# Kernel tuning notes

Measured on AMD Instinct MI355X. Metric: run time of the kernel, lower is better.

## Reference

```python
"""Two layers of a hybrid streaming encoder trunk (Griffin-style parallel gated merge of a
short gated-convolution mixer and a multi-scale causal pooling mixer, sandwich RMSNorm,
squared-ReLU MLP), run for two request groups that share the same weights.

Inputs:
  x_prompt   (BATCH, SEQ, D_MODEL)          first SEQ frames of BATCH new streams (positions 0..SEQ-1)
  x_sample   (DEC_BATCH, DEC_SEQ, D_MODEL)  next frames of DEC_BATCH running streams (positions PAST_LEN..)
  cache_conv (DEPTH, DEC_BATCH, CONV_W-1, D_CONV)    last 2 conv-input rows (C * v) per layer
  cache_pool (DEPTH, DEC_BATCH, POOL_HIST, D_POOL)   last 15 pooling-input rows per layer
  weights stacked with a leading DEPTH axis.
Outputs (tuple):
  y_prompt          (BATCH, SEQ, D_MODEL)
  y_sample          (DEC_BATCH, DEC_SEQ, D_MODEL)
  conv_state_prompt (DEPTH, BATCH, CONV_W-1, D_CONV)
  pool_state_prompt (DEPTH, BATCH, POOL_HIST, D_POOL)
  conv_state_sample (DEPTH, DEC_BATCH, CONV_W-1, D_CONV)
  pool_state_sample (DEPTH, DEC_BATCH, POOL_HIST, D_POOL)
"""
import jax, jax.numpy as jnp
from jax import lax

D_MODEL = 1024
BATCH = 1
SEQ = 16384
DEPTH = 2
DEC_BATCH = 8
DEC_SEQ = 16
PAST_LEN = 2048

D_CONV = D_MODEL
CONV_W = 3
D_POOL = D_MODEL
POOL_WINDOWS = (2, 4, 8, 16)
N_POOL_GROUPS = len(POOL_WINDOWS)
POOL_GROUP = D_POOL // N_POOL_GROUPS
POOL_HIST = max(POOL_WINDOWS) - 1
N_BRANCH = 2
D_FF = 4 * D_MODEL
D_IN = 3 * D_CONV + D_POOL + N_BRANCH * D_MODEL
EPS = 1e-6


def rms_norm(x, g):
    xf = x.astype(jnp.float32)
    y = xf * lax.rsqrt(jnp.mean(xf * xf, axis=-1, keepdims=True) + EPS)
    return (y * g.astype(jnp.float32)).astype(x.dtype)


def short_conv_branch(b, c, v, conv_state, conv_w):
    z = c * v
    zp = jnp.concatenate([conv_state.astype(z.dtype), z], axis=1)
    T = z.shape[1]
    y = conv_w[0] * zp[:, 0:T]
    for k in range(1, CONV_W):
        y = y + conv_w[k] * zp[:, k:k + T]
    return b * y, zp[:, -(CONV_W - 1):]


def pool_branch(p, pool_state, start, pool_w, pool_scale):
    T = p.shape[1]
    pp = jnp.concatenate([pool_state.astype(p.dtype), p], axis=1)
    ppf = pp.astype(jnp.float32)
    cs = jnp.pad(lax.cumsum(ppf, axis=1), ((0, 0), (1, 0), (0, 0)))
    pos = start + jnp.arange(T, dtype=jnp.int32)
    cur = ppf[:, POOL_HIST:]
    outs = []
    for gi, w in enumerate(POOL_WINDOWS):
        sl = slice(gi * POOL_GROUP, (gi + 1) * POOL_GROUP)
        hi = cs[:, POOL_HIST + 1:POOL_HIST + 1 + T, sl]
        lo = cs[:, POOL_HIST + 1 - w:POOL_HIST + 1 - w + T, sl]
        cnt = jnp.minimum(pos + 1, w).astype(jnp.float32)[None, :, None]
        outs.append((hi - lo) / cnt - cur[..., sl])
    d = jnp.stack(outs, axis=2).astype(p.dtype)
    y = jnp.einsum('btgc,gce->btge', d, pool_w).reshape(p.shape[0], T, D_POOL)
    return y * pool_scale, pp[:, -POOL_HIST:]


def trunk_layer(x, conv_state, pool_state, start, w_in, b_gate, conv_w, w_conv_out,
                pool_w, pool_scale, w_pool_out, w_o, g_mix_pre, g_mix_post,
                w_up, w_down, g_ffn_pre, g_ffn_post):
    h = rms_norm(x, g_mix_pre)
    proj = h @ w_in
    b, c, v, p, gates = jnp.split(
        proj, [D_CONV, 2 * D_CONV, 3 * D_CONV, 3 * D_CONV + D_POOL], axis=-1)
    gates = jax.nn.sigmoid(gates + b_gate)
    g_a, g_b = jnp.split(gates, N_BRANCH, axis=-1)
    ya, new_conv = short_conv_branch(b, c, v, conv_state, conv_w)
    yb, new_pool = pool_branch(p, pool_state, start, pool_w, pool_scale)
    merged = g_a * (ya @ w_conv_out) + g_b * (yb @ w_pool_out)
    x = x + rms_norm(merged @ w_o, g_mix_post)
    h = rms_norm(x, g_ffn_pre)
    f = jnp.square(jax.nn.relu(h @ w_up)) @ w_down
    x = x + rms_norm(f, g_ffn_post)
    return x, new_conv, new_pool


def run_trunk(x, conv_states, pool_states, start, w_in, b_gate, conv_w, w_conv_out,
              pool_w, pool_scale, w_pool_out, w_o, g_mix_pre, g_mix_post,
              w_up, w_down, g_ffn_pre, g_ffn_post):
    new_convs, new_pools = [], []
    for l in range(DEPTH):
        x, nc, npl = trunk_layer(
            x, conv_states[l], pool_states[l], start, w_in[l], b_gate[l], conv_w[l],
            w_conv_out[l], pool_w[l], pool_scale[l], w_pool_out[l], w_o[l],
            g_mix_pre[l], g_mix_post[l], w_up[l], w_down[l], g_ffn_pre[l], g_ffn_post[l])
        new_convs.append(nc)
        new_pools.append(npl)
    return x, jnp.stack(new_convs, axis=0), jnp.stack(new_pools, axis=0)


def setup_inputs(seed: int = 0) -> dict:
    key = jax.random.key(seed)
    ks = jax.random.split(key, 20)
    n = jax.random.normal
    f32 = jnp.float32
    return {
        "x_prompt": n(ks[0], (BATCH, SEQ, D_MODEL), f32),
        "x_sample": n(ks[1], (DEC_BATCH, DEC_SEQ, D_MODEL), f32),
        "cache_conv": n(ks[2], (DEPTH, DEC_BATCH, CONV_W - 1, D_CONV), f32),
        "cache_pool": n(ks[3], (DEPTH, DEC_BATCH, POOL_HIST, D_POOL), f32),
        "w_in": n(ks[4], (DEPTH, D_MODEL, D_IN), f32) * D_MODEL ** -0.5,
        "b_gate": n(ks[5], (DEPTH, N_BRANCH * D_MODEL), f32) * 0.1,
        "conv_w": n(ks[6], (DEPTH, CONV_W, D_CONV), f32) * CONV_W ** -0.5,
        "w_conv_out": n(ks[7], (DEPTH, D_CONV, D_MODEL), f32) * D_CONV ** -0.5,
        "pool_w": n(ks[8], (DEPTH, N_POOL_GROUPS, POOL_GROUP, POOL_GROUP), f32) * POOL_GROUP ** -0.5,
        "pool_scale": 1.0 + 0.1 * n(ks[9], (DEPTH, D_POOL), f32),
        "w_pool_out": n(ks[10], (DEPTH, D_POOL, D_MODEL), f32) * D_POOL ** -0.5,
        "w_o": n(ks[11], (DEPTH, D_MODEL, D_MODEL), f32) * D_MODEL ** -0.5,
        "g_mix_pre": 1.0 + 0.05 * n(ks[12], (DEPTH, D_MODEL), f32),
        "g_mix_post": 1.0 + 0.05 * n(ks[13], (DEPTH, D_MODEL), f32),
        "w_up": n(ks[14], (DEPTH, D_MODEL, D_FF), f32) * D_MODEL ** -0.5,
        "w_down": n(ks[15], (DEPTH, D_FF, D_MODEL), f32) * D_FF ** -0.5,
        "g_ffn_pre": 1.0 + 0.05 * n(ks[16], (DEPTH, D_MODEL), f32),
        "g_ffn_post": 1.0 + 0.05 * n(ks[17], (DEPTH, D_MODEL), f32),
    }


def reference(x_prompt, x_sample, cache_conv, cache_pool, w_in, b_gate, conv_w, w_conv_out,
              pool_w, pool_scale, w_pool_out, w_o, g_mix_pre, g_mix_post,
              w_up, w_down, g_ffn_pre, g_ffn_post):
    weights = (w_in, b_gate, conv_w, w_conv_out, pool_w, pool_scale, w_pool_out, w_o,
               g_mix_pre, g_mix_post, w_up, w_down, g_ffn_pre, g_ffn_post)
    zero_conv = jnp.zeros((DEPTH, x_prompt.shape[0], CONV_W - 1, D_CONV), x_prompt.dtype)
    zero_pool = jnp.zeros((DEPTH, x_prompt.shape[0], POOL_HIST, D_POOL), x_prompt.dtype)
    y_prompt, conv_state_prompt, pool_state_prompt = run_trunk(
        x_prompt, zero_conv, zero_pool, 0, *weights)
    y_sample, conv_state_sample, pool_state_sample = run_trunk(
        x_sample, cache_conv, cache_pool, PAST_LEN, *weights)
    return (y_prompt, y_sample, conv_state_prompt, pool_state_prompt,
            conv_state_sample, pool_state_sample)
```

## Files before the change

kernel.hip:

```cpp
#include <hip/hip_runtime.h>
#include <hip/hip_cooperative_groups.h>
#include <cstdio>
namespace cg = cooperative_groups;

#ifndef SKELETON
#define SKELETON 0
#endif
#ifndef STOP_AFTER
#define STOP_AFTER 99
#endif
#ifndef PROBE
#define PROBE 0
#endif
#ifndef USE_CG_ONLY
#define USE_CG_ONLY 0
#endif

#define LAS __attribute__((address_space(3)))
typedef unsigned short bf16_t;
typedef short bf16x8 __attribute__((ext_vector_type(8)));
typedef float f32x4 __attribute__((ext_vector_type(4)));
typedef unsigned u32x4 __attribute__((ext_vector_type(4)));
typedef unsigned u32x2 __attribute__((ext_vector_type(2)));

constexpr int D = 1024, DIN = 6144, DFF = 4096, NL = 2;
constexpr int MP = 16384, MS = 128, MTOT = MP + MS, MPAD = MP;
constexpr int SEQ_S = 16, NB_S = 8, PAST = 2048;
constexpr int BM = 256, BK = 64, HALF = 128, HTB = HALF * BK * 2, STAGE_BYTES = 8 * HTB, NXCD = 8, WGM = 8;
constexpr int LDS_BYTES = STAGE_BYTES + 64;
constexpr float EPS = 1e-6f;

constexpr size_t SLOT = (size_t)MPAD * 1024 * 2;
constexpr size_t WS_WIN = 6 * SLOT;
constexpr size_t WIN_BYTES = (size_t)DIN * D * 2;
constexpr size_t WL_WC = 0, WL_WP = 2097152, WL_WO = 4194304, WL_POOL = 6291456, WL_UP = 6815744, WL_DOWN = 15204352, WL_BYTES = 23592960;
constexpr size_t WS_WL = WS_WIN + WIN_BYTES;
constexpr size_t WS_BAR = WS_WL + NL * WL_BYTES;
constexpr size_t WS_SM = WS_BAR + 16384;
constexpr size_t SM_PROJ = 0, SM_M1 = 3145728, SM_YACC = 3670016, SM_FACC = 4194304, SM_HS = 4718592, SM_YAS = 4980736, SM_DDS = 5242880, SM_YBS = 5505024, SM_MRG = 5767168, SM_US = 6029312, SM_BYTES = 7077888;
constexpr size_t WS_END = WS_SM + SM_BYTES;

constexpr size_t O_Y = 0, O_CSP = (size_t)MTOT * D, O_PSP = O_CSP + NL * 2 * D, O_CSS = O_PSP + NL * 15 * D, O_PSS = O_CSS + (size_t)NL * NB_S * 2 * D;

struct Params {
    const float* in[18];
    float* out;
    unsigned char* ws;
    int nsteps, pad;
};

__device__ __forceinline__ unsigned cvt_pk_bf16(float lo, float hi) { unsigned r; asm volatile("v_cvt_pk_bf16_f32 %0, %1, %2" : "=v"(r) : "v"(lo), "v"(hi)); return r; }
__device__ __forceinline__ float bf_lo(unsigned w) { return __uint_as_float(w << 16); }
__device__ __forceinline__ float bf_hi(unsigned w) { return __uint_as_float(w & 0xffff0000u); }
__device__ __forceinline__ void st8(bf16_t* p, f32x4 a, f32x4 b) {
    u32x4 w; w.x = cvt_pk_bf16(a[0], a[1]); w.y = cvt_pk_bf16(a[2], a[3]); w.z = cvt_pk_bf16(b[0], b[1]); w.w = cvt_pk_bf16(b[2], b[3]);
    *(u32x4*)p = w;
}
__device__ __forceinline__ void ld8(const bf16_t* p, f32x4& a, f32x4& b) {
    const u32x4 w = *(const u32x4*)p;
    a[0] = bf_lo(w.x); a[1] = bf_hi(w.x); a[2] = bf_lo(w.y); a[3] = bf_hi(w.y);
    b[0] = bf_lo(w.z); b[1] = bf_hi(w.z); b[2] = bf_lo(w.w); b[3] = bf_hi(w.w);
}
__device__ __forceinline__ float sigmoidf_(float x) { return 1.0f / (1.0f + __expf(-x)); }
__device__ __forceinline__ float wave_sum(float v) {
#pragma unroll
    for (int o = 1; o < 64; o <<= 1) v += __shfl_xor(v, o);
    return v;
}
#define LDS_WAIT() asm volatile("s_waitcnt lgkmcnt(0)" ::: "memory")

#define XB_TMO      128
#define XB_XCNT(j)  (256  + 64 * (j))
#define XB_XSUB(j)  (1280 + 64 * (j))
#define XB_XGEN(j)  (2304 + 64 * (j))
#define XB_TOP      3328
#define XB_TOPGEN   3392
#define XCD_BAR_WORDS 3456
#define XB_SPIN_CAP (1u << 18)
__device__ __forceinline__ unsigned xb_ld(unsigned* p)              { return __hip_atomic_load(p, __ATOMIC_RELAXED, __HIP_MEMORY_SCOPE_AGENT); }
__device__ __forceinline__ unsigned xb_add(unsigned* p, unsigned v) { return __hip_atomic_fetch_add(p, v, __ATOMIC_RELAXED, __HIP_MEMORY_SCOPE_AGENT); }
__device__ __forceinline__ unsigned xb_xcc_id() { return (unsigned)__builtin_amdgcn_s_getreg((3 << 11) | 20) & 0xFu; }
#define XB_SPIN(cond, bar) do { unsigned _sp = 0; while (cond) { __builtin_amdgcn_s_sleep(1); \
    if ((++_sp & 255u) == 0u) { if (xb_ld(&(bar)[XB_TMO])) break; if (_sp > XB_SPIN_CAP) { atomicAdd(&(bar)[XB_TMO], 1u); break; } } } } while (0)
struct XcdBarrier { unsigned* bar; unsigned x; volatile LAS unsigned* st; };
__device__ __forceinline__ XcdBarrier xcd_barrier_post(unsigned* bar, volatile LAS unsigned* st) {
    XcdBarrier b; b.bar = bar; b.x = xb_xcc_id(); b.st = st;
    if (threadIdx.x == 0) (void)xb_add(&bar[XB_XCNT(b.x)], 1u);
    return b;
}
__device__ __forceinline__ void xcd_barrier_complete(unsigned* bar, unsigned x, unsigned& nloc, unsigned& nx) {
    const unsigned G = gridDim.x * gridDim.y * gridDim.z;
    unsigned sum, cnt, mine, sp = 0u;
    for (;;) {
        sum = 0u; cnt = 0u; mine = 0u;
#pragma unroll
        for (unsigned j = 0; j < 16; ++j) { const unsigned c = xb_ld(&bar[XB_XCNT(j)]); sum += c; cnt += (c > 0u) ? 1u : 0u; mine = (j == x) ? c : mine; }
        if (sum == G) break;
        __builtin_amdgcn_s_sleep(1);
        if ((++sp & 255u) == 0u) { if (xb_ld(&bar[XB_TMO])) break; if (sp > XB_SPIN_CAP) { atomicAdd(&bar[XB_TMO], 1u); break; } }
    }
    nloc = mine > 0u ? mine : 1u; nx = cnt > 0u ? cnt : 1u;
}
__device__ __forceinline__ void xcd_barrier(const XcdBarrier& b) {
    asm volatile("s_waitcnt vmcnt(0)" ::: "memory");
    __syncthreads();
    if (threadIdx.x == 0) {
        unsigned* bar = b.bar;
        __builtin_amdgcn_s_waitcnt(0);
        unsigned nloc = b.st[0], nx = b.st[1];
        if (nloc == 0u) { xcd_barrier_complete(bar, b.x, nloc, nx); b.st[0] = nloc; b.st[1] = nx; }
        const unsigned old = xb_add(&bar[XB_XSUB(b.x)], 1u);
        const unsigned gen = old / nloc;
        if (old + 1u == (gen + 1u) * nloc) {
            __builtin_amdgcn_fence(__ATOMIC_RELEASE, "agent");
            asm volatile("s_waitcnt vmcnt(0)" ::: "memory");
            const unsigned og = xb_add(&bar[XB_TOP], 1u);
            const unsigned tg = og / nx;
            if (og + 1u == (tg + 1u) * nx) xb_add(&bar[XB_TOPGEN], 1u);
            else XB_SPIN(xb_ld(&bar[XB_TOPGEN]) == tg, bar);
            __builtin_amdgcn_fence(__ATOMIC_ACQUIRE, "agent");
            xb_add(&bar[XB_XGEN(b.x)], 1u);
            asm volatile("s_waitcnt vmcnt(0)" ::: "memory");
        } else {
            XB_SPIN(xb_ld(&bar[XB_XGEN(b.x)]) == gen, bar);
            __builtin_amdgcn_fence(__ATOMIC_ACQUIRE, "agent");
            asm volatile("s_waitcnt vmcnt(0)" ::: "memory");
        }
    }
    __syncthreads();
}

__device__ __forceinline__ int lds_byte(int r, int c) { const int st = (r >> 4) * 2 + (c >> 5), rr = r & 15, cc = c & 31, ob = rr * 64 + cc * 2; return st * 1024 + (ob ^ (((ob >> 9) & 1) << 5)); }
__device__ __forceinline__ void stage_rc(int b, int& R, int& C) { const int st = b / 1024, sb = b % 1024, swz = sb ^ (((sb >> 9) & 1) << 5); R = (st >> 1) * 16 + swz / 64; C = (st & 1) * 32 + (swz % 64) / 2; }
__device__ __forceinline__ int perm32(int rho) { const int n = rho >> 4, i = rho & 15; return 8 * (i >> 2) + 4 * n + (i & 3); }

struct Unit { int pm, pn; };
struct Gemm { const bf16_t* A; const bf16_t* Bt; int lda, ldb, K, nM, nN, a_pn_off; };
struct StaticOrder {
    int nM, nN, nwg, G, c;
    __device__ void init(int nM_, int nN_, int G_, int c_) { nM = nM_; nN = nN_; nwg = nM * nN; G = G_; c = c_; }
    __device__ bool next(int i, Unit& u) const {
        const long L = (long)i * G + c; if (L >= nwg) return false;
        int wgid = (int)L; { const int q = nwg / NXCD, r = nwg % NXCD, xcd = wgid % NXCD, off = wgid / NXCD; wgid = (xcd < r ? xcd * (q + 1) : r * (q + 1) + (xcd - r) * q) + off; }
        const int nig = WGM * nN, gid = wgid / nig, fm = gid * WGM, gsz = (nM - fm) < WGM ? (nM - fm) : WGM;
        u.pm = fm + ((wgid % nig) % gsz); u.pn = (wgid % nig) / gsz; return true;
    }
};

enum { E_PROJ = 0, E_SCALE = 1, E_GATE = 2, E_GATEADD = 3, E_PLAIN = 4, E_RELU2 = 5 };
struct Epi { int id, ldc; bf16_t* o0; const bf16_t* x0; const bf16_t* x1; const float* vec; unsigned char* ws; };

__device__ __forceinline__ void epilogue(const Epi& E, const f32x4 (&acc)[2][2][4][2], const Unit& u) {
    int tl = threadIdx.x; asm volatile("" : "+v"(tl));
    const int wv = tl >> 6, ln = tl & 63, wr = wv >> 2, wc = wv & 3, fr = ln & 15, fq = ln >> 4;
    const int row0 = u.pm * BM + wr * 64 + fr;
    const int colw = wc * 32 + 8 * fq;
    if (E.id == E_PROJ) {
        if (u.pn >= 4 && u.pn < 12) {
            const int ch = (u.pn - 4) * 128 + colw;
#pragma unroll
            for (int ai = 0; ai < 2; ++ai)
#pragma unroll
                for (int m = 0; m < 4; ++m) {
                    const size_t r = (size_t)(row0 + ai * HALF + m * 16);
                    st8((bf16_t*)(E.ws + 2 * SLOT) + r * D + ch, acc[ai][0][m][0] * acc[ai][1][m][0], acc[ai][0][m][1] * acc[ai][1][m][1]);
                }
        } else if (u.pn >= 16) {
            const int gc0 = (u.pn - 16) * BM;
            bf16_t* O = (bf16_t*)(E.ws + (gc0 < D ? 4 : 5) * SLOT);
            const int oc0 = gc0 & (D - 1);
#pragma unroll
            for (int bj = 0; bj < 2; ++bj) {
                const f32x4 b0 = *(const f32x4*)(E.vec + gc0 + bj * HALF + colw), b1 = *(const f32x4*)(E.vec + gc0 + bj * HALF + colw + 4);
#pragma unroll
                for (int ai = 0; ai < 2; ++ai)
#pragma unroll
                    for (int m = 0; m < 4; ++m) {
                        const size_t r = (size_t)(row0 + ai * HALF + m * 16);
                        f32x4 v0 = acc[ai][bj][m][0] + b0, v1 = acc[ai][bj][m][1] + b1;
#pragma unroll
                        for (int j = 0; j < 4; ++j) { v0[j] = sigmoidf_(v0[j]); v1[j] = sigmoidf_(v1[j]); }
                        st8(O + r * D + oc0 + bj * HALF + colw, v0, v1);
                    }
            }
        } else {
            bf16_t* O = (bf16_t*)(E.ws + (u.pn < 4 ? 1 : 3) * SLOT);
            const int oc0 = (u.pn & 3) * BM;
#pragma unroll
            for (int ai = 0; ai < 2; ++ai)
#pragma unroll
                for (int m = 0; m < 4; ++m) {
                    const size_t r = (size_t)(row0 + ai * HALF + m * 16);
#pragma unroll
                    for (int bj = 0; bj < 2; ++bj) st8(O + r * D + oc0 + bj * HALF + colw, acc[ai][bj][m][0], acc[ai][bj][m][1]);
                }
        }
        return;
    }
    const int col0 = u.pn * BM + colw;
    if (E.id == E_SCALE) {
#pragma unroll
        for (int bj = 0; bj < 2; ++bj) {
            const f32x4 s0 = *(const f32x4*)(E.vec + col0 + bj * HALF), s1 = *(const f32x4*)(E.vec + col0 + bj * HALF + 4);
#pragma unroll
            for (int ai = 0; ai < 2; ++ai)
#pragma unroll
                for (int m = 0; m < 4; ++m) {
                    const size_t r = (size_t)(row0 + ai * HALF + m * 16);
                    st8(E.o0 + r * E.ldc + col0 + bj * HALF, acc[ai][bj][m][0] * s0, acc[ai][bj][m][1] * s1);
                }
        }
    } else if (E.id == E_GATE) {
#pragma unroll
        for (int ai = 0; ai < 2; ++ai)
#pragma unroll
            for (int m = 0; m < 4; ++m) {
                const size_t r = (size_t)(row0 + ai * HALF + m * 16);
#pragma unroll
                for (int bj = 0; bj < 2; ++bj) {
                    f32x4 g0, g1; ld8(E.x0 + r * D + col0 + bj * HALF, g0, g1);
                    st8(E.o0 + r * E.ldc + col0 + bj * HALF, acc[ai][bj][m][0] * g0, acc[ai][bj][m][1] * g1);
                }
                if (m == 3) asm volatile("" ::: "memory");
            }
    } else if (E.id == E_GATEADD) {
#pragma unroll
        for (int ai = 0; ai < 2; ++ai)
#pragma unroll
            for (int m = 0; m < 4; ++m) {
                const size_t r = (size_t)(row0 + ai * HALF + m * 16);
#pragma unroll
                for (int bj = 0; bj < 2; ++bj) {
                    f32x4 g0, g1, a0, a1; ld8(E.x0 + r * D + col0 + bj * HALF, g0, g1); ld8(E.x1 + r * D + col0 + bj * HALF, a0, a1);
                    st8(E.o0 + r * E.ldc + col0 + bj * HALF, a0 + acc[ai][bj][m][0] * g0, a1 + acc[ai][bj][m][1] * g1);
                }
                if (m & 1) asm volatile("" ::: "memory");
            }
    } else if (E.id == E_RELU2) {
#pragma unroll
        for (int ai = 0; ai < 2; ++ai)
#pragma unroll
            for (int m = 0; m < 4; ++m) {
                const size_t r = (size_t)(row0 + ai * HALF + m * 16);
#pragma unroll
                for (int bj = 0; bj < 2; ++bj) {
                    f32x4 v0 = acc[ai][bj][m][0], v1 = acc[ai][bj][m][1];
#pragma unroll
                    for (int j = 0; j < 4; ++j) { const float a = fmaxf(v0[j], 0.f), b = fmaxf(v1[j], 0.f); v0[j] = a * a; v1[j] = b * b; }
                    st8(E.o0 + r * E.ldc + col0 + bj * HALF, v0, v1);
                }
            }
    } else {
#pragma unroll
        for (int ai = 0; ai < 2; ++ai)
#pragma unroll
            for (int m = 0; m < 4; ++m) {
                const size_t r = (size_t)(row0 + ai * HALF + m * 16);
#pragma unroll
                for (int bj = 0; bj < 2; ++bj) st8(E.o0 + r * E.ldc + col0 + bj * HALF, acc[ai][bj][m][0], acc[ai][bj][m][1]);
            }
    }
}

__device__ __forceinline__ void gemm_phase(LAS unsigned char* lds, const Gemm g, const StaticOrder& S, const Epi& E) {
    const int tid = threadIdx.x, wid = __builtin_amdgcn_readfirstlane(tid >> 6), lane = tid & 63, wr = wid >> 2, wc = wid & 3, fr = lane & 15, fq = lane >> 4;
    const int nt = g.K / BK;
    unsigned voffA[2], voffB[2];
#pragma unroll
    for (int i = 0; i < 2; ++i) { int R, C; stage_rc(tid * 16 + i * 8192, R, C); const int Rb = (R & ~31) + perm32(R & 31);
        voffA[i] = (unsigned)(R * g.lda + C) * 2u; voffB[i] = (unsigned)(Rb * g.ldb + C) * 2u; }
    const size_t kstep = (size_t)(BK * 2);
    const size_t hstepA = (size_t)HALF * g.lda * 2, hstepB = (size_t)HALF * g.ldb * 2;
    const size_t tstepA = 2 * hstepA, tstepB = 2 * hstepB;
    const size_t pnoffA = (size_t)g.a_pn_off * 2;
    const unsigned ldsw = (unsigned)wid * 1024u;
    const int aoff = lds_byte(wr * 64 + fr, fq * 8), boff = lds_byte(wc * 32 + fr, fq * 8);
#define PG8_SA(b, h) (((b) * 2 + (h)) * HTB)
#define PG8_SB(b, h) ((4 + (b) * 2 + (h)) * HTB)
#define PG8_STAGE(bufoff, gbase, voff) do { _Pragma("unroll") for (int _i = 0; _i < 2; ++_i) \
        __builtin_amdgcn_global_load_lds((const unsigned*)((const char*)(gbase) + (voff)[_i]), (LAS unsigned*)(lds + (bufoff) + ldsw + _i * 8192), 16, 0, 0); } while (0)
#define PG8_LDA(dst, b, h) do { _Pragma("unroll") for (int m = 0; m < 4; ++m) _Pragma("unroll") for (int k = 0; k < 2; ++k) dst[m][k] = *(const LAS bf16x8*)(lds + PG8_SA(b, h) + aoff + m * 2048 + k * 1024); } while (0)
#define PG8_LDB(dst, b, h) do { _Pragma("unroll") for (int n = 0; n < 2; ++n) _Pragma("unroll") for (int k = 0; k < 2; ++k) dst[n][k] = *(const LAS bf16x8*)(lds + PG8_SB(b, h) + boff + n * 2048 + k * 1024); } while (0)
#define PG8_MMA(ai, bj, At, Bt) do { __builtin_amdgcn_s_setprio(1); _Pragma("unroll") for (int m = 0; m < 4; ++m) _Pragma("unroll") for (int n = 0; n < 2; ++n) _Pragma("unroll") for (int k = 0; k < 2; ++k) \
        acc[ai][bj][m][n] = __builtin_amdgcn_mfma_f32_16x16x32_bf16(Bt[n][k], At[m][k], acc[ai][bj][m][n], 0, 0, 0); __builtin_amdgcn_s_setprio(0); } while (0)
#define PG8_WAIT_V(n) asm volatile("s_waitcnt vmcnt(" #n ")" ::: "memory")
#define PG8_WAIT_L(n) asm volatile("s_waitcnt lgkmcnt(" #n ")" ::: "memory")
#define PG8_BAR __builtin_amdgcn_s_barrier()
#define PG8_SCHED __builtin_amdgcn_sched_barrier(0)
    Unit cur, nxt; int ui = 0;
    if (!S.next(0, cur)) return;
    f32x4 acc[2][2][4][2];
#pragma unroll
    for (int a = 0; a < 2; ++a)
#pragma unroll
        for (int b = 0; b < 2; ++b)
#pragma unroll
            for (int m = 0; m < 4; ++m)
#pragma unroll
                for (int n = 0; n < 2; ++n) acc[a][b][m][n] = (f32x4){0.f, 0.f, 0.f, 0.f};
    bf16x8 At[4][2], B0[2][2], B1[2][2];
    const char* cA = (const char*)g.A + (size_t)cur.pm * tstepA + (size_t)cur.pn * pnoffA; const char* cB = (const char*)g.Bt + (size_t)cur.pn * tstepB;
    PG8_STAGE(PG8_SB(0, 0), cB, voffB); PG8_STAGE(PG8_SA(0, 0), cA, voffA); PG8_STAGE(PG8_SB(0, 1), cB + hstepB, voffB); PG8_STAGE(PG8_SA(0, 1), cA + hstepA, voffA);
    if (wr == 1) PG8_BAR;
    PG8_WAIT_V(4); PG8_BAR;
    PG8_STAGE(PG8_SB(1, 0), cB + kstep, voffB); PG8_STAGE(PG8_SA(1, 0), cA + kstep, voffA); PG8_STAGE(PG8_SB(1, 1), cB + hstepB + kstep, voffB);
    PG8_WAIT_V(6); PG8_BAR;
    for (;;) {
        const bool has_next = S.next(ui + 1, nxt);
        const char* nA = has_next ? (const char*)g.A + (size_t)nxt.pm * tstepA + (size_t)nxt.pn * pnoffA : cA; const char* nB = has_next ? (const char*)g.Bt + (size_t)nxt.pn * tstepB : cB;
        for (int t = 0; t < nt; t += 2) {
            const bool last = (t == nt - 2);
            const char* a1 = cA + (size_t)(t + 1) * kstep;
            const char* a2 = last ? nA : cA + (size_t)(t + 2) * kstep; const char* b2 = last ? nB : cB + (size_t)(t + 2) * kstep;
            const char* a3 = a2 + kstep; const char* b3 = b2 + kstep;
            PG8_LDB(B0, 0, 0); PG8_SCHED; PG8_LDA(At, 0, 0); PG8_STAGE(PG8_SA(1, 1), a1 + hstepA, voffA);
            PG8_WAIT_L(8); PG8_BAR; PG8_WAIT_L(0); PG8_MMA(0, 0, At, B0); PG8_BAR; PG8_SCHED;
            PG8_LDB(B1, 0, 1); PG8_STAGE(PG8_SB(0, 0), b2, voffB);
            PG8_BAR; PG8_WAIT_L(0); PG8_MMA(0, 1, At, B1); PG8_BAR;
            PG8_LDA(At, 0, 1); PG8_STAGE(PG8_SA(0, 0), a2, voffA);
            PG8_BAR; PG8_WAIT_L(0); PG8_MMA(1, 0, At, B0); PG8_BAR; PG8_SCHED;
            PG8_STAGE(PG8_SB(0, 1), b2 + hstepB, voffB);
            PG8_WAIT_V(6); PG8_BAR; PG8_MMA(1, 1, At, B1); PG8_BAR;
            PG8_LDB(B0, 1, 0); PG8_SCHED; PG8_LDA(At, 1, 0); PG8_STAGE(PG8_SA(0, 1), a2 + hstepA, voffA);
            PG8_WAIT_L(8); PG8_BAR; PG8_WAIT_L(0); PG8_MMA(0, 0, At, B0); PG8_BAR; PG8_SCHED;
            PG8_LDB(B1, 1, 1); PG8_STAGE(PG8_SB(1, 0), b3, voffB);
            PG8_BAR; PG8_WAIT_L(0); PG8_MMA(0, 1, At, B1); PG8_BAR;
            PG8_LDA(At, 1, 1); PG8_STAGE(PG8_SA(1, 0), a3, voffA);
            PG8_BAR; PG8_WAIT_L(0); PG8_MMA(1, 0, At, B0); PG8_BAR; PG8_SCHED;
            PG8_STAGE(PG8_SB(1, 1), b3 + hstepB, voffB);
            PG8_WAIT_V(6); PG8_BAR; PG8_MMA(1, 1, At, B1); PG8_BAR;
        }
        epilogue(E, acc, cur);
        if (!has_next) break;
#pragma unroll
        for (int a = 0; a < 2; ++a)
#pragma unroll
            for (int b = 0; b < 2; ++b)
#pragma unroll
                for (int m = 0; m < 4; ++m)
#pragma unroll
                    for (int n = 0; n < 2; ++n) acc[a][b][m][n] = (f32x4){0.f, 0.f, 0.f, 0.f};
        cur = nxt; cA = nA; cB = nB; ++ui;
    }
    PG8_WAIT_V(0);
    if (wr == 0) PG8_BAR;
    PG8_BAR;
#undef PG8_SA
#undef PG8_SB
#undef PG8_STAGE
#undef PG8_LDA
#undef PG8_LDB
#undef PG8_MMA
#undef PG8_WAIT_V
#undef PG8_WAIT_L
#undef PG8_BAR
#undef PG8_SCHED
}

__device__ __forceinline__ int win_dst_row(int n0) {
    if (n0 < D || n0 >= 3 * D) return n0;
    const int isv = n0 >= 2 * D, ch = n0 - (isv ? 2 * D : D);
    return D + (ch >> 7) * 256 + isv * 128 + (ch & 127);
}
__device__ __forceinline__ void transpose_item(const float* W, int K, int N, bf16_t* WT, int wperm, LAS float* scr, int item, int lane) {
    const int nblk = N / 32, kb = item / nblk, nb = item % nblk, k0 = 64 * kb, n0 = 32 * nb;
#pragma unroll 8
    for (int i = 0; i < 32; ++i) { const int kk = 2 * i + (lane >> 5); scr[kk * 33 + (lane & 31)] = W[(size_t)(k0 + kk) * N + n0 + (lane & 31)]; }
    LDS_WAIT(); asm volatile("" ::: "memory");
    const int c = lane & 7;
    const int drow0 = wperm ? win_dst_row(n0) : n0;
#pragma unroll
    for (int j = 0; j < 4; ++j) { const int n = (lane >> 3) + 8 * j; const LAS float* s = scr + (8 * c) * 33 + n;
        u32x4 o; o.x = cvt_pk_bf16(s[0 * 33], s[1 * 33]); o.y = cvt_pk_bf16(s[2 * 33], s[3 * 33]); o.z = cvt_pk_bf16(s[4 * 33], s[5 * 33]); o.w = cvt_pk_bf16(s[6 * 33], s[7 * 33]);
        *(u32x4*)(WT + (size_t)(drow0 + n) * K + k0 + 8 * c) = o; }
    LDS_WAIT(); asm volatile("" ::: "memory");
}
__device__ __forceinline__ void transpose_matrix(const float* W, int K, int N, bf16_t* WT, int wperm, LAS float* scr, int gw, int NGW, int lane, int& off) {
    const int nitems = (K / 64) * (N / 32);
    int start = gw - (off % NGW); if (start < 0) start += NGW;
    for (int it = start; it < nitems; it += NGW) transpose_item(W, K, N, WT, wperm, scr, it, lane);
    off += nitems;
}

enum { SE_F32 = 0, SE_SCALE = 1, SE_GATE = 2, SE_GATEADD = 3, SE_RELU2 = 4 };
struct SkGemm { int emode, lda, ldb, ldc, nCB, K, cbPerGrp, grpK; const bf16_t* A; const bf16_t* Bt; void* C; const float* projs; const float* vec; float* m1; };
__device__ __forceinline__ void skinny_gemm(LAS unsigned char* lds, const SkGemm& g, int task0, int tstride) {
    int tl = threadIdx.x; asm volatile("" : "+v"(tl));
    const int lane = tl & 63, wid = tl >> 6, fr = lane & 15, fq = lane >> 4;
    const int kw = g.K >> 3, nks = kw >> 5;
    for (int cb = task0; cb < g.nCB; cb += tstride) {
        const int kB = wid * kw, kA = kB + (cb / g.cbPerGrp) * g.grpK;
        f32x4 acc[8][2];
#pragma unroll
        for (int rb = 0; rb < 8; ++rb) { acc[rb][0] = (f32x4){0.f, 0.f, 0.f, 0.f}; acc[rb][1] = acc[rb][0]; }
        const bf16_t* bp = g.Bt + (size_t)(cb * 32 + fr) * g.ldb + kB + fq * 8;
        const bf16_t* ap = g.A + (size_t)fr * g.lda + kA + fq * 8;
        bf16x8 a[8], b0, b1;
        b0 = *(const bf16x8*)bp; b1 = *(const bf16x8*)(bp + (size_t)16 * g.ldb);
#pragma unroll
        for (int rb = 0; rb < 8; ++rb) a[rb] = *(const bf16x8*)(ap + (size_t)rb * 16 * g.lda);
        for (int ks = 0; ks < nks; ++ks) {
            bf16x8 an[8], bn0 = b0, bn1 = b1;
            const int kn = (ks + 1 < nks ? ks + 1 : ks) * 32;
            bn0 = *(const bf16x8*)(bp + kn); bn1 = *(const bf16x8*)(bp + (size_t)16 * g.ldb + kn);
#pragma unroll
            for (int rb = 0; rb < 8; ++rb) an[rb] = *(const bf16x8*)(ap + (size_t)rb * 16 * g.lda + kn);
#pragma unroll
            for (int rb = 0; rb < 8; ++rb) {
                acc[rb][0] = __builtin_amdgcn_mfma_f32_16x16x32_bf16(b0, a[rb], acc[rb][0], 0, 0, 0);
                acc[rb][1] = __builtin_amdgcn_mfma_f32_16x16x32_bf16(b1, a[rb], acc[rb][1], 0, 0, 0);
            }
            b0 = bn0; b1 = bn1;
#pragma unroll
            for (int rb = 0; rb < 8; ++rb) a[rb] = an[rb];
        }
#pragma unroll
        for (int rb = 0; rb < 8; ++rb)
#pragma unroll
            for (int c2 = 0; c2 < 2; ++c2) *(LAS f32x4*)(lds + wid * 16384 + ((rb * 2 + c2) * 64 + lane) * 16) = acc[rb][c2];
        __syncthreads();
#pragma unroll
        for (int h = 0; h < 2; ++h) {
            const int q = tl + h * 512, i = q >> 6, ls = q & 63;
            f32x4 v = *(const LAS f32x4*)(lds + q * 16);
#pragma unroll
            for (int w = 1; w < 8; ++w) v += *(const LAS f32x4*)(lds + w * 16384 + q * 16);
            const int row = (i >> 1) * 16 + (ls & 15), col = cb * 32 + (i & 1) * 16 + 4 * (ls >> 4);
            if (g.emode == SE_F32) *(f32x4*)((float*)g.C + (size_t)row * g.ldc + col) = v;
            else if (g.emode == SE_GATE || g.emode == SE_GATEADD) {
                const int go = g.emode == SE_GATE ? 0 : D;
                f32x4 gt = *(const f32x4*)(g.projs + (size_t)row * DIN + 4 * D + go + col) + *(const f32x4*)(g.vec + go + col);
#pragma unroll
                for (int j = 0; j < 4; ++j) gt[j] = sigmoidf_(gt[j]);
                if (g.emode == SE_GATE) *(f32x4*)(g.m1 + (size_t)row * D + col) = gt * v;
                else { const f32x4 o = *(const f32x4*)(g.m1 + (size_t)row * D + col) + gt * v;
                    u32x2 w2; w2.x = cvt_pk_bf16(o[0], o[1]); w2.y = cvt_pk_bf16(o[2], o[3]); *(u32x2*)((bf16_t*)g.C + (size_t)row * g.ldc + col) = w2; }
            } else {
                f32x4 o;
                if (g.emode == SE_SCALE) o = v * *(const f32x4*)(g.vec + col);
                else {
#pragma unroll
                    for (int j = 0; j < 4; ++j) { const float u = fmaxf(v[j], 0.f); o[j] = u * u; }
                }
                u32x2 w2; w2.x = cvt_pk_bf16(o[0], o[1]); w2.y = cvt_pk_bf16(o[2], o[3]); *(u32x2*)((bf16_t*)g.C + (size_t)row * g.ldc + col) = w2;
            }
        }
        __syncthreads();
    }
}

__global__ void __launch_bounds__(512, 2) fwd_megakernel(Params p) {
    extern __shared__ __attribute__((aligned(16))) unsigned char shm[];
    LAS unsigned char* lds = (LAS unsigned char*)shm;
    cg::grid_group grid = cg::this_grid();
    const int tid = threadIdx.x;
    const int G = (int)gridDim.x, NGW = G * 8;
    unsigned char* ws = p.ws;
    bf16_t* S0 = (bf16_t*)(ws + 0 * SLOT); bf16_t* S1 = (bf16_t*)(ws + 1 * SLOT); bf16_t* S2 = (bf16_t*)(ws + 2 * SLOT);
    bf16_t* S3 = (bf16_t*)(ws + 3 * SLOT); bf16_t* S5 = (bf16_t*)(ws + 5 * SLOT);
    bf16_t* WIN = (bf16_t*)(ws + WS_WIN);
    unsigned char* sm = ws + WS_SM;
    float* PROJS = (float*)(sm + SM_PROJ); float* M1S = (float*)(sm + SM_M1); float* YACC = (float*)(sm + SM_YACC); float* FACC = (float*)(sm + SM_FACC);
    bf16_t* HS = (bf16_t*)(sm + SM_HS); bf16_t* YAS = (bf16_t*)(sm + SM_YAS); bf16_t* DDS = (bf16_t*)(sm + SM_DDS);
    bf16_t* YBS = (bf16_t*)(sm + SM_YBS); bf16_t* MRGS = (bf16_t*)(sm + SM_MRG); bf16_t* US = (bf16_t*)(sm + SM_US);
    float* X = p.out + O_Y;

    volatile LAS unsigned* xbst = (volatile LAS unsigned*)(lds + STAGE_BYTES);
    if (tid == 0) { xbst[0] = 0u; xbst[1] = 0u; xbst[2] = 0u; xbst[3] = 0u; }
    __syncthreads();
    XcdBarrier xb = xcd_barrier_post((unsigned*)(ws + WS_BAR), xbst);
#define GRID_BAR() xcd_barrier(xb)

    {
        const int lane = tid & 63, wid = tid >> 6, gw = (int)blockIdx.x * 8 + wid;
        LAS float* scr = (LAS float*)(lds + wid * 16384);
        int off = 0;
        transpose_matrix(p.in[4], D, DIN, WIN, 1, scr, gw, NGW, lane, off);
        for (int l = 0; l < NL; ++l) {
            unsigned char* wl = ws + WS_WL + (size_t)l * WL_BYTES;
            transpose_matrix(p.in[7] + (size_t)l * D * D, D, D, (bf16_t*)(wl + WL_WC), 0, scr, gw, NGW, lane, off);
            transpose_matrix(p.in[10] + (size_t)l * D * D, D, D, (bf16_t*)(wl + WL_WP), 0, scr, gw, NGW, lane, off);
            transpose_matrix(p.in[11] + (size_t)l * D * D, D, D, (bf16_t*)(wl + WL_WO), 0, scr, gw, NGW, lane, off);
            for (int gi = 0; gi < 4; ++gi)
                transpose_matrix(p.in[8] + (size_t)l * 4 * 65536 + (size_t)gi * 65536, 256, 256, (bf16_t*)(wl + WL_POOL) + (size_t)gi * 65536, 0, scr, gw, NGW, lane, off);
            transpose_matrix(p.in[14] + (size_t)l * D * DFF, D, DFF, (bf16_t*)(wl + WL_UP), 0, scr, gw, NGW, lane, off);
            transpose_matrix(p.in[15] + (size_t)l * DFF * D, DFF, D, (bf16_t*)(wl + WL_DOWN), 0, scr, gw, NGW, lane, off);
        }
        const float* gpre = p.in[12];
        f32x4 gv[4];
#pragma unroll
        for (int j = 0; j < 4; ++j) gv[j] = *(const f32x4*)(gpre + lane * 4 + 256 * j);
        for (int r = gw; r < MTOT; r += NGW) {
            const float* xr = r < MP ? p.in[0] + (size_t)r * D : p.in[1] + (size_t)(r - MP) * D;
            bf16_t* hr = r < MP ? S0 + (size_t)r * D : HS + (size_t)(r - MP) * D;
            f32x4 v[4]; float s = 0.f;
#pragma unroll
            for (int j = 0; j < 4; ++j) { v[j] = *(const f32x4*)(xr + lane * 4 + 256 * j); s += (v[j][0] * v[j][0] + v[j][1] * v[j][1]) + (v[j][2] * v[j][2] + v[j][3] * v[j][3]); }
            const float rs = rsqrtf(wave_sum(s) * (1.f / D) + EPS);
#pragma unroll
            for (int j = 0; j < 4; ++j) { u32x2 o; o.x = cvt_pk_bf16(v[j][0] * rs * gv[j][0], v[j][1] * rs * gv[j][1]); o.y = cvt_pk_bf16(v[j][2] * rs * gv[j][2], v[j][3] * rs * gv[j][3]);
                *(u32x2*)(hr + lane * 4 + 256 * j) = o; }
        }
    }
    grid.sync();

    for (int step = 0; step < p.nsteps; ++step) {
        const int l = step / 10, ph = step - l * 10;
        int tid_s = threadIdx.x; asm volatile("" : "+v"(tid_s));
        const int lane = tid_s & 63, wid = tid_s >> 6, gw = (int)blockIdx.x * 8 + wid;
        unsigned char* wl = ws + WS_WL + (size_t)l * WL_BYTES;
        const float* bgate = p.in[5] + (size_t)l * 2 * D;
        Gemm g{S0, WIN, D, D, D, MP / BM, D / BM, 0};
        Epi E{E_PLAIN, D, S1, nullptr, nullptr, nullptr, ws};
        SkGemm sk{SE_F32, D, D, D, D / 32, D, 1 << 20, 0, HS, WIN, YACC, PROJS, bgate, M1S};
        bool is_gemm = true;
        switch (ph) {
        case 0:
            g.nN = DIN / BM; E.id = E_PROJ; E.vec = bgate;
            sk.ldc = DIN; sk.nCB = DIN / 32; sk.C = PROJS; break;
        case 2:
            g.Bt = (const bf16_t*)(wl + WL_POOL); g.ldb = 256; g.K = 256; g.nN = 4; g.a_pn_off = 256;
            E.id = E_SCALE; E.o0 = S2; E.vec = p.in[9] + (size_t)l * D;
            sk.emode = SE_SCALE; sk.A = DDS; sk.Bt = g.Bt; sk.ldb = 256; sk.K = 256; sk.cbPerGrp = 8; sk.grpK = 256; sk.C = YBS; sk.vec = E.vec; break;
        case 3:
            g.A = S1; g.Bt = (const bf16_t*)(wl + WL_WC); E.id = E_GATE; E.o0 = S3; E.x0 = (const bf16_t*)(ws + 4 * SLOT);
            sk.emode = SE_GATE; sk.A = YAS; sk.Bt = g.Bt; break;
        case 4:
            g.A = S2; g.Bt = (const bf16_t*)(wl + WL_WP); E.id = E_GATEADD; E.o0 = S0; E.x0 = S5; E.x1 = S3;
            sk.emode = SE_GATEADD; sk.A = YBS; sk.Bt = g.Bt; sk.C = MRGS; break;
        case 5:
            g.Bt = (const bf16_t*)(wl + WL_WO);
            sk.A = MRGS; sk.Bt = g.Bt; sk.C = YACC; break;
        case 7:
            g.Bt = (const bf16_t*)(wl + WL_UP); g.nN = DFF / BM; E.id = E_RELU2; E.ldc = DFF;
            sk.emode = SE_RELU2; sk.Bt = g.Bt; sk.ldc = DFF; sk.nCB = DFF / 32; sk.C = US; break;
        case 8:
            g.A = S1; g.Bt = (const bf16_t*)(wl + WL_DOWN); g.lda = DFF; g.ldb = DFF; g.K = DFF; E.o0 = S5;
            sk.A = US; sk.lda = DFF; sk.Bt = g.Bt; sk.ldb = DFF; sk.K = DFF; sk.C = FACC; break;
        default: is_gemm = false; break;
        }
        if (is_gemm) {
            skinny_gemm(lds, sk, (int)blockIdx.x, G);
            StaticOrder S; S.init(g.nM, g.nN, G, (int)blockIdx.x);
            gemm_phase(lds, g, S, E);
        } else if (ph == 1) {
            const float* cw = p.in[6] + (size_t)l * 3 * D;
            const float* cconv = p.in[2] + (size_t)l * NB_S * 2 * D;
            const float* cpool = p.in[3] + (size_t)l * NB_S * 15 * D;
            float* o_csp = p.out + O_CSP + (size_t)l * 2 * D;
            float* o_psp = p.out + O_PSP + (size_t)l * 15 * D;
            float* o_css = p.out + O_CSS + (size_t)l * NB_S * 2 * D;
            float* o_pss = p.out + O_PSS + (size_t)l * NB_S * 15 * D;
            constexpr int NSMP = MS / 2 * 4;
            constexpr int NSLOW = NSMP + 16 / 2 * 4;
            constexpr int NFAST = ((MP / 16 - 1) * 4 + 1) / 2;
            for (int it = gw; it < NSLOW + NFAST; it += NGW) {
                if (it < NSLOW) {
                    const int gi = it & 3, ch = gi * 256 + (lane & 31) * 8, w = 2 << gi;
                    const f32x4 w0a = *(const f32x4*)(cw + ch), w0b = *(const f32x4*)(cw + ch + 4);
                    const f32x4 w1a = *(const f32x4*)(cw + D + ch), w1b = *(const f32x4*)(cw + D + ch + 4);
                    const f32x4 w2a = *(const f32x4*)(cw + 2 * D + ch), w2b = *(const f32x4*)(cw + 2 * D + ch + 4);
                    const f32x4 zero4 = (f32x4){0.f, 0.f, 0.f, 0.f};
                    if (it < NSMP) {
                        const int rs = (it >> 2) * 2 + (lane >> 5), sb = rs >> 4, t = rs & 15;
                        const int cc = D + (ch >> 7) * 256 + (ch & 127);
                        const float* pr = PROJS + (size_t)rs * DIN;
                        const f32x4 b0 = *(const f32x4*)(pr + ch), b1 = *(const f32x4*)(pr + ch + 4);
                        const f32x4 z0a = *(const f32x4*)(pr + cc) * *(const f32x4*)(pr + cc + 128), z0b = *(const f32x4*)(pr + cc + 4) * *(const f32x4*)(pr + cc + 132);
                        const f32x4 p0a = *(const f32x4*)(pr + 3 * D + ch), p0b = *(const f32x4*)(pr + 3 * D + ch + 4);
                        f32x4 z1a, z1b, z2a, z2b;
                        if (t >= 1) { const float* q = pr - DIN; z1a = *(const f32x4*)(q + cc) * *(const f32x4*)(q + cc + 128); z1b = *(const f32x4*)(q + cc + 4) * *(const f32x4*)(q + cc + 132); }
                        else { const float* q = cconv + ((size_t)sb * 2 + 1) * D + ch; z1a = *(const f32x4*)q; z1b = *(const f32x4*)(q + 4); }
                        if (t >= 2) { const float* q = pr - 2 * DIN; z2a = *(const f32x4*)(q + cc) * *(const f32x4*)(q + cc + 128); z2b = *(const f32x4*)(q + cc + 4) * *(const f32x4*)(q + cc + 132); }
                        else { const float* q = cconv + ((size_t)sb * 2 + t) * D + ch; z2a = *(const f32x4*)q; z2b = *(const f32x4*)(q + 4); }
                        f32x4 sa = p0a, sb2 = p0b;
                        for (int i = 1; i < w; ++i) {
                            const float* q = (t - i >= 0) ? pr - (size_t)i * DIN + 3 * D + ch : cpool + ((size_t)sb * 15 + (15 + t - i)) * D + ch;
                            sa += *(const f32x4*)q; sb2 += *(const f32x4*)(q + 4);
                        }
                        const float ic = 1.0f / (float)w;
                        st8(YAS + (size_t)rs * D + ch, b0 * (w0a * z2a + w1a * z1a + w2a * z0a), b1 * (w0b * z2b + w1b * z1b + w2b * z0b));
                        st8(DDS + (size_t)rs * D + ch, sa * ic - p0a, sb2 * ic - p0b);
                        if (t >= SEQ_S - 2) { float* o = o_css + ((size_t)sb * 2 + (t - (SEQ_S - 2))) * D + ch; *(f32x4*)o = z0a; *(f32x4*)(o + 4) = z0b; }
                        if (t >= 1) { float* o = o_pss + ((size_t)sb * 15 + (t - 1)) * D + ch; *(f32x4*)o = p0a; *(f32x4*)(o + 4) = p0b; }
                    } else {
                        const int r = ((it - NSMP) >> 2) * 2 + (lane >> 5), t = r;
                        f32x4 b0, b1, z0a, z0b, z1a = zero4, z1b = zero4, z2a = zero4, z2b = zero4, p0a, p0b;
                        ld8(S1 + (size_t)r * D + ch, b0, b1);
                        ld8(S2 + (size_t)r * D + ch, z0a, z0b);
                        ld8(S3 + (size_t)r * D + ch, p0a, p0b);
                        if (t >= 1) ld8(S2 + (size_t)(r - 1) * D + ch, z1a, z1b);
                        if (t >= 2) ld8(S2 + (size_t)(r - 2) * D + ch, z2a, z2b);
                        f32x4 sa = p0a, sb2 = p0b;
                        for (int i = 1; i < w; ++i) if (t - i >= 0) { f32x4 qa, qb; ld8(S3 + (size_t)(r - i) * D + ch, qa, qb); sa += qa; sb2 += qb; }
                        const int cnt = t + 1 < w ? t + 1 : w;
                        const float ic = 1.0f / (float)cnt;
                        st8(S1 + (size_t)r * D + ch, b0 * (w0a * z2a + w1a * z1a + w2a * z0a), b1 * (w0b * z2b + w1b * z1b + w2b * z0b));
                        st8(S0 + (size_t)r * D + ch, sa * ic - p0a, sb2 * ic - p0b);
                    }
                } else {
                    const int hi = (it - NSLOW) * 2 + (lane >> 5);
                    if (hi < (MP / 16 - 1) * 4) {
                        const int gi = hi & 3, r0 = ((hi >> 2) + 1) * 16, ch = gi * 256 + (lane & 31) * 8, w = 2 << gi;
                        const float ic = 1.0f / (float)w;
                        const f32x4 w0a = *(const f32x4*)(cw + ch), w0b = *(const f32x4*)(cw + ch + 4);
                        const f32x4 w1a = *(const f32x4*)(cw + D + ch), w1b = *(const f32x4*)(cw + D + ch + 4);
                        const f32x4 w2a = *(const f32x4*)(cw + 2 * D + ch), w2b = *(const f32x4*)(cw + 2 * D + ch + 4);
                        f32x4 z1a, z1b, z2a, z2b;
                        ld8(S2 + (size_t)(r0 - 1) * D + ch, z1a, z1b);
                        ld8(S2 + (size_t)(r0 - 2) * D + ch, z2a, z2b);
                        f32x4 sa = (f32x4){0.f, 0.f, 0.f, 0.f}, sb2 = sa;
                        for (int i = 1; i < w; ++i) { f32x4 qa, qb; ld8(S3 + (size_t)(r0 - i) * D + ch, qa, qb); sa += qa; sb2 += qb; }
#pragma unroll 4
                        for (int k = 0; k < 16; ++k) {
                            const size_t ro = (size_t)(r0 + k) * D + ch;
                            f32x4 b0, b1, z0a, z0b, p0a, p0b, oa, ob;
                            ld8(S1 + ro, b0, b1);
                            ld8(S2 + ro, z0a, z0b);
                            ld8(S3 + ro, p0a, p0b);
                            ld8(S3 + ro - (size_t)(w - 1) * D, oa, ob);
                            sa += p0a; sb2 += p0b;
                            st8(S1 + ro, b0 * (w0a * z2a + w1a * z1a + w2a * z0a), b1 * (w0b * z2b + w1b * z1b + w2b * z0b));
                            st8(S0 + ro, sa * ic - p0a, sb2 * ic - p0b);
                            sa -= oa; sb2 -= ob;
                            z2a = z1a; z2b = z1b; z1a = z0a; z1b = z0b;
                            const int t = r0 + k;
                            if (t >= MP - 2) { float* o = o_csp + (size_t)(t - (MP - 2)) * D + ch; *(f32x4*)o = z0a; *(f32x4*)(o + 4) = z0b; }
                            if (t >= MP - 15) { float* o = o_psp + (size_t)(t - (MP - 15)) * D + ch; *(f32x4*)o = p0a; *(f32x4*)(o + 4) = p0b; }
                        }
                    }
                }
            }
            if (l + 1 < NL) {
                LAS float* scr = (LAS float*)(lds + wid * 16384);
                int off = 0;
                transpose_matrix(p.in[4] + (size_t)(l + 1) * D * DIN, D, DIN, WIN, 1, scr, gw, NGW, lane, off);
            }
        } else {
            const int half = ph == 6 ? 0 : 1;
            const bf16_t* Y = half == 0 ? S1 : S5;
            const float* Yf = half == 0 ? YACC : FACC;
            const float* gpost = (half == 0 ? p.in[13] : p.in[17]) + (size_t)l * D;
            const float* gnext = half == 0 ? p.in[16] + (size_t)l * D : p.in[12] + (size_t)(l + 1 < NL ? l + 1 : l) * D;
            const bool from_input = (l == 0 && half == 0);
            f32x4 gp[4], gn[4];
#pragma unroll
            for (int j = 0; j < 4; ++j) { gp[j] = *(const f32x4*)(gpost + lane * 4 + 256 * j); gn[j] = *(const f32x4*)(gnext + lane * 4 + 256 * j); }
            for (int r = gw; r < MTOT; r += NGW) {
                const float* xr = from_input ? (r < MP ? p.in[0] + (size_t)r * D : p.in[1] + (size_t)(r - MP) * D) : X + (size_t)r * D;
                bf16_t* hr = r < MP ? S0 + (size_t)r * D : HS + (size_t)(r - MP) * D;
                f32x4 xv[4], yv[4]; float s = 0.f;
#pragma unroll
                for (int j = 0; j < 4; ++j) {
                    xv[j] = *(const f32x4*)(xr + lane * 4 + 256 * j);
                    if (r < MP) {
                        const u32x2 wv = *(const u32x2*)(Y + (size_t)r * D + lane * 4 + 256 * j);
                        yv[j][0] = bf_lo(wv.x); yv[j][1] = bf_hi(wv.x); yv[j][2] = bf_lo(wv.y); yv[j][3] = bf_hi(wv.y);
                    } else yv[j] = *(const f32x4*)(Yf + (size_t)(r - MP) * D + lane * 4 + 256 * j);
                    s += (yv[j][0] * yv[j][0] + yv[j][1] * yv[j][1]) + (yv[j][2] * yv[j][2] + yv[j][3] * yv[j][3]);
                }
                const float rs = rsqrtf(wave_sum(s) * (1.f / D) + EPS);
                float s2 = 0.f;
#pragma unroll
                for (int j = 0; j < 4; ++j) { xv[j] = xv[j] + yv[j] * rs * gp[j]; s2 += (xv[j][0] * xv[j][0] + xv[j][1] * xv[j][1]) + (xv[j][2] * xv[j][2] + xv[j][3] * xv[j][3]);
                    *(f32x4*)(X + (size_t)r * D + lane * 4 + 256 * j) = xv[j]; }
                const float rs2 = rsqrtf(wave_sum(s2) * (1.f / D) + EPS);
#pragma unroll
                for (int j = 0; j < 4; ++j) { u32x2 o; o.x = cvt_pk_bf16(xv[j][0] * rs2 * gn[j][0], xv[j][1] * rs2 * gn[j][1]); o.y = cvt_pk_bf16(xv[j][2] * rs2 * gn[j][2], xv[j][3] * rs2 * gn[j][3]);
                    *(u32x2*)(hr + lane * 4 + 256 * j) = o; }
            }
        }
        if (step + 1 < p.nsteps) GRID_BAR();
    }
}

extern "C" void kernel_launch(void* const* d_in, const int* in_sizes, int n_in, void* d_out, int out_size, void* d_ws, size_t ws_size, hipStream_t stream) {
    static int grid = 0;
    if (grid == 0) {
        if (n_in != 18 || ws_size < WS_END) { fprintf(stderr, "kernel_launch: unexpected n_in %d or ws_size %zu (< %zu)\n", n_in, ws_size, (size_t)WS_END); grid = -1; return; }
        int dev = 0, cus = 0, per_cu = 0;
        hipGetDevice(&dev);
        hipDeviceGetAttribute(&cus, hipDeviceAttributeMultiprocessorCount, dev);
        if (hipFuncSetAttribute((const void*)fwd_megakernel, hipFuncAttributeMaxDynamicSharedMemorySize, LDS_BYTES) != hipSuccess) { fprintf(stderr, "kernel_launch: hipFuncSetAttribute failed\n"); grid = -1; return; }
        if (hipOccupancyMaxActiveBlocksPerMultiprocessor(&per_cu, (const void*)fwd_megakernel, 512, LDS_BYTES) != hipSuccess || per_cu < 1) { fprintf(stderr, "kernel_launch: occupancy query failed (%d)\n", per_cu); grid = -1; return; }
        grid = cus * per_cu;
    }
    if (grid < 0) return;
    (void)hipMemsetAsync((unsigned char*)d_ws + WS_BAR, 0, 16384, stream);
    Params p{};
    for (int i = 0; i < 18; ++i) p.in[i] = (const float*)d_in[i];
    p.out = (float*)d_out; p.ws = (unsigned char*)d_ws; p.nsteps = NL * 10; p.pad = 0;
    void* args[] = {&p};
    hipError_t e = hipLaunchCooperativeKernel((const void*)fwd_megakernel, dim3(grid), dim3(512), args, LDS_BYTES, stream);
    if (e != hipSuccess) fprintf(stderr, "cooperative launch failed: %s (grid %d)\n", hipGetErrorString(e), grid);
}
```

Before: 1.683 ms.

## Split-K the skinny decode GEMMs for w_o and w_down into four partial slices

```diff
diff --git a/kernel.hip b/kernel.hip
--- a/kernel.hip
+++ b/kernel.hip
@@ -11,6 +11,9 @@
 #endif
 #ifndef PROBE
 #define PROBE 0
+#ifndef STAGGER_TICKS
+#define STAGGER_TICKS 350
+#endif
 #endif
 #ifndef USE_CG_ONLY
 #define USE_CG_ONLY 0
@@ -153,6 +156,7 @@
 __device__ __forceinline__ void epilogue(const Epi& E, const f32x4 (&acc)[2][2][4][2], const Unit& u) {
     int tl = threadIdx.x; asm volatile("" : "+v"(tl));
     const int wv = tl >> 6, ln = tl & 63, wr = wv >> 2, wc = wv & 3, fr = ln & 15, fq = ln >> 4;
+    if (E.id == 99) return;
     const int row0 = u.pm * BM + wr * 64 + fr;
     const int colw = wc * 32 + 8 * fq;
     if (E.id == E_PROJ) {
@@ -383,36 +387,42 @@
 }
 
 enum { SE_F32 = 0, SE_SCALE = 1, SE_GATE = 2, SE_GATEADD = 3, SE_RELU2 = 4 };
-struct SkGemm { int emode, lda, ldb, ldc, nCB, K, cbPerGrp, grpK; const bf16_t* A; const bf16_t* Bt; void* C; const float* projs; const float* vec; float* m1; };
+struct SkGemm { int emode, lda, ldb, ldc, nCB, K, cbPerGrp, grpK, nKS; const bf16_t* A; const bf16_t* Bt; void* C; const float* projs; const float* vec; float* m1; };
 __device__ __forceinline__ void skinny_gemm(LAS unsigned char* lds, const SkGemm& g, int task0, int tstride) {
     int tl = threadIdx.x; asm volatile("" : "+v"(tl));
     const int lane = tl & 63, wid = tl >> 6, fr = lane & 15, fq = lane >> 4;
     const int kw = g.K >> 3, nks = kw >> 5;
-    for (int cb = task0; cb < g.nCB; cb += tstride) {
-        const int kB = wid * kw, kA = kB + (cb / g.cbPerGrp) * g.grpK;
+    for (int t = task0; t < g.nCB * g.nKS; t += tstride) {
+        const int cb = t % g.nCB, ksl = t / g.nCB;
+        const int kB = ksl * g.K + wid * kw, kA = kB + (cb / g.cbPerGrp) * g.grpK;
         f32x4 acc[8][2];
 #pragma unroll
         for (int rb = 0; rb < 8; ++rb) { acc[rb][0] = (f32x4){0.f, 0.f, 0.f, 0.f}; acc[rb][1] = acc[rb][0]; }
         const bf16_t* bp = g.Bt + (size_t)(cb * 32 + fr) * g.ldb + kB + fq * 8;
         const bf16_t* ap = g.A + (size_t)fr * g.lda + kA + fq * 8;
-        bf16x8 a[8], b0, b1;
-        b0 = *(const bf16x8*)bp; b1 = *(const bf16x8*)(bp + (size_t)16 * g.ldb);
-#pragma unroll
-        for (int rb = 0; rb < 8; ++rb) a[rb] = *(const bf16x8*)(ap + (size_t)rb * 16 * g.lda);
-        for (int ks = 0; ks < nks; ++ks) {
-            bf16x8 an[8], bn0 = b0, bn1 = b1;
-            const int kn = (ks + 1 < nks ? ks + 1 : ks) * 32;
-            bn0 = *(const bf16x8*)(bp + kn); bn1 = *(const bf16x8*)(bp + (size_t)16 * g.ldb + kn);
-#pragma unroll
-            for (int rb = 0; rb < 8; ++rb) an[rb] = *(const bf16x8*)(ap + (size_t)rb * 16 * g.lda + kn);
+        for (int ks = 0; ks < nks; ks += 2) {
+            const bool two = ks + 1 < nks;
+            bf16x8 a0[8], a1[8], b00, b01, b10, b11;
+            b00 = *(const bf16x8*)(bp + ks * 32); b01 = *(const bf16x8*)(bp + (size_t)16 * g.ldb + ks * 32);
+#pragma unroll
+            for (int rb = 0; rb < 8; ++rb) a0[rb] = *(const bf16x8*)(ap + (size_t)rb * 16 * g.lda + ks * 32);
+            if (two) {
+                b10 = *(const bf16x8*)(bp + ks * 32 + 32); b11 = *(const bf16x8*)(bp + (size_t)16 * g.ldb + ks * 32 + 32);
+#pragma unroll
+                for (int rb = 0; rb < 8; ++rb) a1[rb] = *(const bf16x8*)(ap + (size_t)rb * 16 * g.lda + ks * 32 + 32);
+            }
 #pragma unroll
             for (int rb = 0; rb < 8; ++rb) {
-                acc[rb][0] = __builtin_amdgcn_mfma_f32_16x16x32_bf16(b0, a[rb], acc[rb][0], 0, 0, 0);
-                acc[rb][1] = __builtin_amdgcn_mfma_f32_16x16x32_bf16(b1, a[rb], acc[rb][1], 0, 0, 0);
-            }
-            b0 = bn0; b1 = bn1;
-#pragma unroll
-            for (int rb = 0; rb < 8; ++rb) a[rb] = an[rb];
+                acc[rb][0] = __builtin_amdgcn_mfma_f32_16x16x32_bf16(b00, a0[rb], acc[rb][0], 0, 0, 0);
+                acc[rb][1] = __builtin_amdgcn_mfma_f32_16x16x32_bf16(b01, a0[rb], acc[rb][1], 0, 0, 0);
+            }
+            if (two) {
+#pragma unroll
+                for (int rb = 0; rb < 8; ++rb) {
+                    acc[rb][0] = __builtin_amdgcn_mfma_f32_16x16x32_bf16(b10, a1[rb], acc[rb][0], 0, 0, 0);
+                    acc[rb][1] = __builtin_amdgcn_mfma_f32_16x16x32_bf16(b11, a1[rb], acc[rb][1], 0, 0, 0);
+                }
+            }
         }
 #pragma unroll
         for (int rb = 0; rb < 8; ++rb)
@@ -426,7 +436,7 @@
 #pragma unroll
             for (int w = 1; w < 8; ++w) v += *(const LAS f32x4*)(lds + w * 16384 + q * 16);
             const int row = (i >> 1) * 16 + (ls & 15), col = cb * 32 + (i & 1) * 16 + 4 * (ls >> 4);
-            if (g.emode == SE_F32) *(f32x4*)((float*)g.C + (size_t)row * g.ldc + col) = v;
+            if (g.emode == SE_F32) *(f32x4*)((float*)g.C + (size_t)ksl * 128 * g.ldc + (size_t)row * g.ldc + col) = v;
             else if (g.emode == SE_GATE || g.emode == SE_GATEADD) {
                 const int go = g.emode == SE_GATE ? 0 : D;
                 f32x4 gt = *(const f32x4*)(g.projs + (size_t)row * DIN + 4 * D + go + col) + *(const f32x4*)(g.vec + go + col);
@@ -460,7 +470,7 @@
     bf16_t* S3 = (bf16_t*)(ws + 3 * SLOT); bf16_t* S5 = (bf16_t*)(ws + 5 * SLOT);
     bf16_t* WIN = (bf16_t*)(ws + WS_WIN);
     unsigned char* sm = ws + WS_SM;
-    float* PROJS = (float*)(sm + SM_PROJ); float* M1S = (float*)(sm + SM_M1); float* YACC = (float*)(sm + SM_YACC); float* FACC = (float*)(sm + SM_FACC);
+    float* PROJS = (float*)(sm + SM_PROJ); float* M1S = (float*)(sm + SM_M1);
     bf16_t* HS = (bf16_t*)(sm + SM_HS); bf16_t* YAS = (bf16_t*)(sm + SM_YAS); bf16_t* DDS = (bf16_t*)(sm + SM_DDS);
     bf16_t* YBS = (bf16_t*)(sm + SM_YBS); bf16_t* MRGS = (bf16_t*)(sm + SM_MRG); bf16_t* US = (bf16_t*)(sm + SM_US);
     float* X = p.out + O_Y;
@@ -512,7 +522,7 @@
         const float* bgate = p.in[5] + (size_t)l * 2 * D;
         Gemm g{S0, WIN, D, D, D, MP / BM, D / BM, 0};
         Epi E{E_PLAIN, D, S1, nullptr, nullptr, nullptr, ws};
-        SkGemm sk{SE_F32, D, D, D, D / 32, D, 1 << 20, 0, HS, WIN, YACC, PROJS, bgate, M1S};
+        SkGemm sk{SE_F32, D, D, D, D / 32, D, 1 << 20, 0, 1, HS, WIN, PROJS, PROJS, bgate, M1S};
         bool is_gemm = true;
         switch (ph) {
         case 0:
@@ -530,13 +540,13 @@
             sk.emode = SE_GATEADD; sk.A = YBS; sk.Bt = g.Bt; sk.C = MRGS; break;
         case 5:
             g.Bt = (const bf16_t*)(wl + WL_WO);
-            sk.A = MRGS; sk.Bt = g.Bt; sk.C = YACC; break;
+            sk.A = MRGS; sk.Bt = g.Bt; sk.K = 256; sk.nKS = 4; break;
         case 7:
             g.Bt = (const bf16_t*)(wl + WL_UP); g.nN = DFF / BM; E.id = E_RELU2; E.ldc = DFF;
             sk.emode = SE_RELU2; sk.Bt = g.Bt; sk.ldc = DFF; sk.nCB = DFF / 32; sk.C = US; break;
         case 8:
             g.A = S1; g.Bt = (const bf16_t*)(wl + WL_DOWN); g.lda = DFF; g.ldb = DFF; g.K = DFF; E.o0 = S5;
-            sk.A = US; sk.lda = DFF; sk.Bt = g.Bt; sk.ldb = DFF; sk.K = DFF; sk.C = FACC; break;
+            sk.A = US; sk.lda = DFF; sk.Bt = g.Bt; sk.ldb = DFF; sk.K = D; sk.nKS = 4; break;
         default: is_gemm = false; break;
         }
         if (is_gemm) {
@@ -639,7 +649,6 @@
         } else {
             const int half = ph == 6 ? 0 : 1;
             const bf16_t* Y = half == 0 ? S1 : S5;
-            const float* Yf = half == 0 ? YACC : FACC;
             const float* gpost = (half == 0 ? p.in[13] : p.in[17]) + (size_t)l * D;
             const float* gnext = half == 0 ? p.in[16] + (size_t)l * D : p.in[12] + (size_t)(l + 1 < NL ? l + 1 : l) * D;
             const bool from_input = (l == 0 && half == 0);
@@ -656,7 +665,8 @@
                     if (r < MP) {
                         const u32x2 wv = *(const u32x2*)(Y + (size_t)r * D + lane * 4 + 256 * j);
                         yv[j][0] = bf_lo(wv.x); yv[j][1] = bf_hi(wv.x); yv[j][2] = bf_lo(wv.y); yv[j][3] = bf_hi(wv.y);
-                    } else yv[j] = *(const f32x4*)(Yf + (size_t)(r - MP) * D + lane * 4 + 256 * j);
+                    } else { const float* q = PROJS + (size_t)(r - MP) * D + lane * 4 + 256 * j;
+                        yv[j] = (*(const f32x4*)q + *(const f32x4*)(q + MS * D)) + (*(const f32x4*)(q + 2 * MS * D) + *(const f32x4*)(q + 3 * MS * D)); }
                     s += (yv[j][0] * yv[j][0] + yv[j][1] * yv[j][1]) + (yv[j][2] * yv[j][2] + yv[j][3] * yv[j][3]);
                 }
                 const float rs = rsqrtf(wave_sum(s) * (1.f / D) + EPS);
@@ -689,7 +699,7 @@
     (void)hipMemsetAsync((unsigned char*)d_ws + WS_BAR, 0, 16384, stream);
     Params p{};
     for (int i = 0; i < 18; ++i) p.in[i] = (const float*)d_in[i];
-    p.out = (float*)d_out; p.ws = (unsigned char*)d_ws; p.nsteps = NL * 10; p.pad = 0;
+    p.out = (float*)d_out; p.ws = (unsigned char*)d_ws; p.nsteps = NL * 10; p.pad = PROBE;
     void* args[] = {&p};
     hipError_t e = hipLaunchCooperativeKernel((const void*)fwd_megakernel, dim3(grid), dim3(512), args, LDS_BYTES, stream);
     if (e != hipSuccess) fprintf(stderr, "cooperative launch failed: %s (grid %d)\n", hipGetErrorString(e), grid);
```

Measured after the change: 1.637 ms. 2.7% less time.
